# Performance work log

Hardware: AMD Instinct MI355X
Metric: run time of the kernel (lower is better)

## Reference

```python
"""Two layers of a bidirectional hybrid encoder trunk with parallel gated token mixers.

Each layer has three sub-layers. Each sub-layer is pre-RMSNorm, adaLN-modulated by the
per-sequence conditioning vector c, and added back through a gated residual:
  1. half-step SwiGLU FFN (macaron, residual weight 1/2)
  2. parallel token mixing. One combined input projection is partitioned into
       A: dense GQA with per-head q/k RMSNorm and 2-D axial rotary positions,
          computed over 128-query blocks
       B: windowed GQA (|t - s| <= 128) with a learned per-head sink logit and the
          shared T5 relative-position bias, computed in banded blocks
       C: multi-head latent attention (low-rank q / kv, decoupled rotary key)
          plus three per-channel sigmoid gates.
     Each branch is projected to D_MODEL, the branches are merged by their gates,
     and one output projection follows.
  3. half-step SwiGLU FFN (macaron, residual weight 1/2)
A final RMSNorm is applied after the last layer.

Inputs : x (BATCH, SEQ, D_MODEL) float32, c (BATCH, D_MODEL) float32, plus per-layer
         parameters stacked on a leading DEPTH axis and one shared T5 bias table.
Output : (BATCH, SEQ, D_MODEL).
"""
import math
import jax, jax.numpy as jnp
from jax import lax

D_MODEL = 1024
BATCH = 32
SEQ = 2048
DEPTH = 2

HEAD_DIM = 64
A_HEADS = 6
A_KV_HEADS = 2
B_HEADS = 6
B_KV_HEADS = 2
C_HEADS = 4
C_Q_RANK = 256
C_KV_RANK = 128
C_NOPE_DIM = 64
C_ROPE_DIM = 32
C_V_DIM = 64
C_QK_DIM = C_NOPE_DIM + C_ROPE_DIM
D_FF = 2816
GRID_W = 64
Q_BLOCK = 128
WINDOW = 128
NUM_BUCKETS = 32
MAX_DISTANCE = 128
ROPE_THETA = 10000.0
ADA_CHUNKS = 9
EPS = 1e-6
NEG_INF = -1e30

A_Q_W = A_HEADS * HEAD_DIM
A_KV_W = A_KV_HEADS * HEAD_DIM
B_Q_W = B_HEADS * HEAD_DIM
B_KV_W = B_KV_HEADS * HEAD_DIM
IN_SIZES = (A_Q_W, A_KV_W, A_KV_W, B_Q_W, B_KV_W, B_KV_W,
            C_Q_RANK, C_KV_RANK, C_ROPE_DIM, D_MODEL, D_MODEL, D_MODEL)
IN_COLS = (A_Q_W + 2 * A_KV_W + B_Q_W + 2 * B_KV_W
           + C_Q_RANK + C_KV_RANK + C_ROPE_DIM + 3 * D_MODEL)


def rms_norm(x, g):
    xf = x.astype(jnp.float32)
    y = xf * lax.rsqrt(jnp.mean(xf * xf, axis=-1, keepdims=True) + EPS)
    return (y * g.astype(jnp.float32)).astype(x.dtype)


def modulate(h, shift, scale):
    return h * (1.0 + scale[:, None, :]) + shift[:, None, :]


def swiglu(h, w_gu, w_down):
    gate, up = jnp.split(h @ w_gu, 2, axis=-1)
    return (jax.nn.silu(gate) * up) @ w_down


def split_cols(y, sizes):
    out, off = [], 0
    for s in sizes:
        out.append(y[..., off:off + s])
        off += s
    return out


def rope_angles(pos, dim):
    inv = ROPE_THETA ** (-jnp.arange(0, dim, 2, dtype=jnp.float32) / dim)
    ang = pos.astype(jnp.float32)[:, None] * inv[None, :]
    return jnp.cos(ang), jnp.sin(ang)


def apply_rope(x, cos, sin):
    half = x.shape[-1] // 2
    xf = x.astype(jnp.float32)
    x1, x2 = xf[..., :half], xf[..., half:]
    cos, sin = cos[:, None, :], sin[:, None, :]
    return jnp.concatenate([x1 * cos - x2 * sin, x1 * sin + x2 * cos], axis=-1).astype(x.dtype)


def axial_rope(x, row_cs, col_cs):
    half = x.shape[-1] // 2
    return jnp.concatenate([apply_rope(x[..., :half], *row_cs),
                            apply_rope(x[..., half:], *col_cs)], axis=-1)


def t5_bucket(rel):
    nb = NUM_BUCKETS // 2
    max_exact = nb // 2
    ret = jnp.where(rel > 0, nb, 0)
    n = jnp.abs(rel)
    large = max_exact + (jnp.log(jnp.maximum(n, 1).astype(jnp.float32) / max_exact)
                         / math.log(MAX_DISTANCE / max_exact) * (nb - max_exact)).astype(jnp.int32)
    large = jnp.minimum(large, nb - 1)
    return ret + jnp.where(n < max_exact, n, large)


def window_bias_mask(rel_bias, seq):
    nblk = seq // Q_BLOCK
    r = jnp.arange(Q_BLOCK)[:, None]
    j = jnp.arange(3 * Q_BLOCK)[None, :]
    rel = j - Q_BLOCK - r
    bias = rel_bias[t5_bucket(rel)].astype(jnp.float32)
    bias = jnp.transpose(bias, (2, 0, 1)).reshape(B_KV_HEADS, B_HEADS // B_KV_HEADS, Q_BLOCK, 3 * Q_BLOCK)
    kpos = jnp.arange(nblk)[:, None, None] * Q_BLOCK - Q_BLOCK + j[None]
    mask = (jnp.abs(rel) <= WINDOW)[None] & (kpos >= 0) & (kpos < seq)
    return bias, mask


def dense_attention(q, k, v, scale):
    b, s, kh, g, dq = q.shape
    nblk = s // Q_BLOCK
    qb = jnp.moveaxis(q.reshape(b, nblk, Q_BLOCK, kh, g, dq), 1, 0)

    def one_block(qi):
        logits = jnp.einsum('bqkgd,bskd->bkgqs', qi, k).astype(jnp.float32) * scale
        p = jax.nn.softmax(logits, axis=-1).astype(v.dtype)
        return jnp.einsum('bkgqs,bskd->bqkgd', p, v)

    out = jnp.moveaxis(lax.map(one_block, qb), 0, 1)
    return out.reshape(b, s, kh * g * v.shape[-1])


def window_attention(q, k, v, bias, mask, sink, scale):
    b, s, kh, g, d = q.shape
    nblk = s // Q_BLOCK
    qb = q.reshape(b, nblk, Q_BLOCK, kh, g, d)

    def band(a):
        pad = jnp.pad(a, ((0, 0), (Q_BLOCK, Q_BLOCK), (0, 0), (0, 0)))
        pb = pad.reshape(b, nblk + 2, Q_BLOCK, kh, a.shape[-1])
        return jnp.concatenate([pb[:, :-2], pb[:, 1:-1], pb[:, 2:]], axis=2)

    kb, vb = band(k), band(v)
    logits = jnp.einsum('bnqkgd,bnskd->bnkgqs', qb, kb).astype(jnp.float32) * scale + bias[None, None]
    logits = jnp.where(mask[None, :, None, None], logits, NEG_INF)
    sink_col = jnp.broadcast_to(sink.astype(jnp.float32).reshape(1, 1, kh, g, 1, 1),
                                logits.shape[:-1] + (1,))
    p = jax.nn.softmax(jnp.concatenate([logits, sink_col], axis=-1), axis=-1)[..., :-1]
    out = jnp.einsum('bnkgqs,bnskd->bnqkgd', p.astype(v.dtype), vb)
    return out.reshape(b, s, kh * g * d)


def token_mix(h, w_in, a_q_norm, a_k_norm, b_sink, c_q_lat_norm, c_w_q_up, c_kv_lat_norm,
              c_w_kv_up, w_br_a, w_br_b, w_br_c, w_out, row_cs, col_cs, seq_cs, win_bias, win_mask):
    b, s, _ = h.shape
    (aq, ak, av, bq, bk, bv, cq_lat, ckv_lat, ck_rope,
     gate_a, gate_b, gate_c) = split_cols(h @ w_in, IN_SIZES)

    qa = axial_rope(rms_norm(aq.reshape(b, s, A_HEADS, HEAD_DIM), a_q_norm), row_cs, col_cs)
    ka = axial_rope(rms_norm(ak.reshape(b, s, A_KV_HEADS, HEAD_DIM), a_k_norm), row_cs, col_cs)
    va = av.reshape(b, s, A_KV_HEADS, HEAD_DIM)
    qa = qa.reshape(b, s, A_KV_HEADS, A_HEADS // A_KV_HEADS, HEAD_DIM)
    o_a = dense_attention(qa, ka, va, HEAD_DIM ** -0.5)

    qb = bq.reshape(b, s, B_KV_HEADS, B_HEADS // B_KV_HEADS, HEAD_DIM)
    kb = bk.reshape(b, s, B_KV_HEADS, HEAD_DIM)
    vb = bv.reshape(b, s, B_KV_HEADS, HEAD_DIM)
    o_b = window_attention(qb, kb, vb, win_bias, win_mask, b_sink, HEAD_DIM ** -0.5)

    qc = (rms_norm(cq_lat, c_q_lat_norm) @ c_w_q_up).reshape(b, s, C_HEADS, C_QK_DIM)
    qc_nope, qc_rope = qc[..., :C_NOPE_DIM], apply_rope(qc[..., C_NOPE_DIM:], *seq_cs)
    kv = (rms_norm(ckv_lat, c_kv_lat_norm) @ c_w_kv_up).reshape(b, s, C_HEADS, C_NOPE_DIM + C_V_DIM)
    kc_nope, vc = kv[..., :C_NOPE_DIM], kv[..., C_NOPE_DIM:]
    kc_rope = jnp.broadcast_to(apply_rope(ck_rope[:, :, None, :], *seq_cs), (b, s, C_HEADS, C_ROPE_DIM))
    qc_full = jnp.concatenate([qc_nope, qc_rope], axis=-1).reshape(b, s, C_HEADS, 1, C_QK_DIM)
    kc_full = jnp.concatenate([kc_nope, kc_rope], axis=-1)
    o_c = dense_attention(qc_full, kc_full, vc, C_QK_DIM ** -0.5)

    merged = (jax.nn.sigmoid(gate_a) * (o_a @ w_br_a)
              + jax.nn.sigmoid(gate_b) * (o_b @ w_br_b)
              + jax.nn.sigmoid(gate_c) * (o_c @ w_br_c))
    return merged @ w_out


def setup_inputs(seed: int = 0) -> dict:
    key = jax.random.key(seed)
    ks = jax.random.split(key, 32)
    L, D = DEPTH, D_MODEL

    def nrm(k, shape, scale):
        return jax.random.normal(k, shape, jnp.float32) * scale

    def gain(k, shape):
        return 1.0 + 0.05 * jax.random.normal(k, shape, jnp.float32)

    return {
        'x': nrm(ks[0], (BATCH, SEQ, D), 1.0),
        'c': nrm(ks[1], (BATCH, D), 1.0),
        'ada_w': nrm(ks[2], (L, D, ADA_CHUNKS * D), 0.5 * D ** -0.5),
        'ada_b': nrm(ks[3], (L, ADA_CHUNKS * D), 0.02),
        'norm_ffn1': gain(ks[4], (L, D)),
        'ffn1_w_gu': nrm(ks[5], (L, D, 2 * D_FF), D ** -0.5),
        'ffn1_w_down': nrm(ks[6], (L, D_FF, D), D_FF ** -0.5),
        'norm_mix': gain(ks[7], (L, D)),
        'w_in': nrm(ks[8], (L, D, IN_COLS), D ** -0.5),
        'a_q_norm': gain(ks[9], (L, HEAD_DIM)),
        'a_k_norm': gain(ks[10], (L, HEAD_DIM)),
        'b_sink': nrm(ks[11], (L, B_HEADS), 1.0),
        'rel_bias': nrm(ks[12], (NUM_BUCKETS, B_HEADS), 0.5),
        'c_q_lat_norm': gain(ks[13], (L, C_Q_RANK)),
        'c_w_q_up': nrm(ks[14], (L, C_Q_RANK, C_HEADS * C_QK_DIM), C_Q_RANK ** -0.5),
        'c_kv_lat_norm': gain(ks[15], (L, C_KV_RANK)),
        'c_w_kv_up': nrm(ks[16], (L, C_KV_RANK, C_HEADS * (C_NOPE_DIM + C_V_DIM)), C_KV_RANK ** -0.5),
        'w_br_a': nrm(ks[17], (L, A_Q_W, D), A_Q_W ** -0.5),
        'w_br_b': nrm(ks[18], (L, B_Q_W, D), B_Q_W ** -0.5),
        'w_br_c': nrm(ks[19], (L, C_HEADS * C_V_DIM, D), (C_HEADS * C_V_DIM) ** -0.5),
        'w_out': nrm(ks[20], (L, D, D), D ** -0.5),
        'norm_ffn2': gain(ks[21], (L, D)),
        'ffn2_w_gu': nrm(ks[22], (L, D, 2 * D_FF), D ** -0.5),
        'ffn2_w_down': nrm(ks[23], (L, D_FF, D), D_FF ** -0.5),
        'final_norm': gain(ks[24], (D,)),
    }


def reference(x, c, ada_w, ada_b, norm_ffn1, ffn1_w_gu, ffn1_w_down, norm_mix, w_in,
              a_q_norm, a_k_norm, b_sink, rel_bias, c_q_lat_norm, c_w_q_up, c_kv_lat_norm,
              c_w_kv_up, w_br_a, w_br_b, w_br_c, w_out, norm_ffn2, ffn2_w_gu, ffn2_w_down,
              final_norm):
    b, s, _ = x.shape
    rows = s // GRID_W
    t = jnp.arange(s)
    row_pos = jnp.repeat(jnp.arange(rows), GRID_W)
    col_pos = jnp.tile(jnp.arange(GRID_W), rows)
    row_cs = rope_angles(row_pos, HEAD_DIM // 2)
    col_cs = rope_angles(col_pos, HEAD_DIM // 2)
    seq_cs = rope_angles(t, C_ROPE_DIM)
    win_bias, win_mask = window_bias_mask(rel_bias, s)
    cond = jax.nn.silu(c)

    for l in range(DEPTH):
        mods = cond @ ada_w[l] + ada_b[l]
        sh1, sc1, g1, sh2, sc2, g2, sh3, sc3, g3 = jnp.split(mods, ADA_CHUNKS, axis=-1)

        h = modulate(rms_norm(x, norm_ffn1[l]), sh1, sc1)
        x = x + 0.5 * g1[:, None, :] * swiglu(h, ffn1_w_gu[l], ffn1_w_down[l])

        h = modulate(rms_norm(x, norm_mix[l]), sh2, sc2)
        x = x + g2[:, None, :] * token_mix(
            h, w_in[l], a_q_norm[l], a_k_norm[l], b_sink[l], c_q_lat_norm[l], c_w_q_up[l],
            c_kv_lat_norm[l], c_w_kv_up[l], w_br_a[l], w_br_b[l], w_br_c[l], w_out[l],
            row_cs, col_cs, seq_cs, win_bias, win_mask)

        h = modulate(rms_norm(x, norm_ffn2[l]), sh3, sc3)
        x = x + 0.5 * g3[:, None, :] * swiglu(h, ffn2_w_gu[l], ffn2_w_down[l])

    return rms_norm(x, final_norm)
```

## Files before the change

### kernel.hip

```cpp
#include <hip/hip_runtime.h>
#include <hip/hip_cooperative_groups.h>
#include <hip/hip_bf16.h>
#include <cstdio>
#include <cstdint>
#include <cmath>
namespace cg = cooperative_groups;
#define GL(T, p) (*(const __attribute__((address_space(1))) T*)(p))
#define GS(T, p) (*(__attribute__((address_space(1))) T*)(p))
#define GLB(T, base, boff) (*(const __attribute__((address_space(1))) T*)((const __attribute__((address_space(1))) char*)(base) + (unsigned)(boff)))
#define GSB(T, base, boff) (*(__attribute__((address_space(1))) T*)((__attribute__((address_space(1))) char*)(base) + (unsigned)(boff)))
__device__ __forceinline__ int lautid() { int t = threadIdx.x; asm volatile("" : "+v"(t)); return t; }
namespace pg8 {
#define PG8_LAS __attribute__((address_space(3)))
typedef unsigned short bf16_t;
typedef short bf16x8 __attribute__((ext_vector_type(8)));
typedef float f32x4 __attribute__((ext_vector_type(4)));
typedef unsigned u32x4 __attribute__((ext_vector_type(4)));
constexpr int BM = 256, BK = 64, HALF = 128, HTB = HALF * BK * 2  , STAGE_BYTES = 8 * HTB, NXCD = 8, WGM = 8;

__host__ __device__ __forceinline__ int lds_byte(int r, int c) { const int st = (r >> 4) * 2 + (c >> 5), rr = r & 15, cc = c & 31, ob = rr * 64 + cc * 2; return st * 1024 + (ob ^ (((ob >> 9) & 1) << 5)); }
__host__ __device__ __forceinline__ void stage_rc(int b, int& R, int& C) { const int st = b / 1024, sb = b % 1024, swz = sb ^ (((sb >> 9) & 1) << 5); R = (st >> 1) * 16 + swz / 64; C = (st & 1) * 32 + (swz % 64) / 2; }
__host__ __device__ __forceinline__ int perm32(int rho) { const int n = rho >> 4, i = rho & 15; return 8 * (i >> 2) + 4 * n + (i & 3); }

struct Unit { int pm, pn, k0, nt, br; };
// ... 172 lines not shown
            }
    }
};
struct EpiRes {
    static constexpr bool PERM = false, AFTER_DRAIN = false;
    const float* base; float* out; const float* gate; bf16_t* AP; const float* gain; const float* sc; float* rowss; PG8_LAS unsigned char* stg; float gscale; int pad;
    __device__ __forceinline__ void operator()(const f32x4 (&acc)[2][2][4][2], const Unit& u, int wr, int wc, int fr, int fq) const {
        typedef unsigned u32x2 __attribute__((ext_vector_type(2)));
        const unsigned row0 = u.pm * BM + wr * 64 + fr, b = u.pm >> 3, col0 = u.pn * BM + wc * 32 + 4 * fq;
        const int lane = fq * 16 + fr, r8 = lane >> 3, c8 = lane & 7;
        PG8_LAS float* st = (PG8_LAS float*)(stg + (wr * 4 + wc) * 2304);
        f32x4 gv[2][2], mu2[2];
#pragma unroll
        for (int bj = 0; bj < 2; ++bj) {
#pragma unroll
            for (int n = 0; n < 2; ++n) gv[bj][n] = GLB(f32x4, gate, (b * NMOD + col0 + bj * HALF + n * 16) * 4u) * gscale;
            const unsigned cb2 = u.pn * BM + bj * HALF + wc * 32 + 4 * c8;
            if (AP) mu2[bj] = GLB(f32x4, gain, cb2 * 4u) * (GLB(f32x4, sc, (b * NMOD + cb2) * 4u) + 1.0f); else mu2[bj] = (f32x4){0.f, 0.f, 0.f, 0.f};
        }
#pragma unroll
        for (int ai = 0; ai < 2; ++ai) {
            f32x4 xb[4][2][2];
#pragma unroll
            for (int m = 0; m < 4; ++m)
#pragma unroll
                for (int bj = 0; bj < 2; ++bj)
#pragma unroll
                    for (int n = 0; n < 2; ++n) xb[m][bj][n] = GLB(f32x4, base, ((row0 + ai * HALF + m * 16) * DM + col0 + bj * HALF + n * 16) * 4u);
#pragma unroll
            for (int m = 0; m < 4; ++m) {
                const unsigned row = row0 + ai * HALF + m * 16, rowb = u.pm * BM + wr * 64 + ai * HALF + m * 16; float ss = 0.f;
#pragma unroll
                for (int bj = 0; bj < 2; ++bj) {
#pragma unroll
                    for (int n = 0; n < 2; ++n) { const f32x4 x = xb[m][bj][n] + gv[bj][n] * acc[ai][bj][m][n];
                        ss += (x[0] * x[0] + x[1] * x[1]) + (x[2] * x[2] + x[3] * x[3]);
                        *(PG8_LAS f32x4*)(st + fr * 36 + n * 16 + fq * 4) = x; }
                    asm volatile("s_waitcnt lgkmcnt(0)" ::: "memory");
#pragma unroll
                    for (int h = 0; h < 2; ++h) { const f32x4 v = *(const PG8_LAS f32x4*)(st + (h * 8 + r8) * 36 + c8 * 4);
                        const unsigned off = (rowb + h * 8 + r8) * DM + u.pn * BM + bj * HALF + wc * 32 + 4 * c8;
                        GSB(f32x4, out, off * 4u) = v;
                        if (AP) { const f32x4 y = v * mu2[bj]; u32x2 w; w.x = cvt_pk_bf16(y[0], y[1]); w.y = cvt_pk_bf16(y[2], y[3]); GSB(u32x2, AP, off * 2u) = w; } }
                    asm volatile("s_waitcnt lgkmcnt(0)" ::: "memory");
                }
                ss += __shfl_xor(ss, 16); ss += __shfl_xor(ss, 32);
                if (fq == 0) GSB(float, rowss, (row * 16 + u.pn * 4 + wc) * 4u) = ss;
            }
        }
    }
};
struct EpiIn {
    static constexpr bool PERM = true, AFTER_DRAIN = false;
    bf16_t* YS; bf16_t* YG; const float* rowss; const float* shW;
    __device__ __forceinline__ void operator()(const f32x4 (&acc)[2][2][4][2], const Unit& u, int wr, int wc, int fr, int fq) const {
        const int row0 = u.pm * BM + wr * 64 + fr, b = u.pm >> 3;
        float rs[2][4]; load_rstd(rowss, row0, rs);
        if (u.pn >= 7) {
#pragma unroll
            for (int bj = 0; bj < 2; ++bj) {
                const int cb = u.pn * BM + bj * HALF, col = cb + wc * 32 + 8 * fq, gc = cb - NYS;
                f32x4 sh[2];
#pragma unroll
                for (int n = 0; n < 2; ++n) sh[n] = GL(f32x4, shW + (size_t)b * NIN + col + 4 * n);
                bf16_t* dst = YG + (size_t)(gc >> 10) * ((size_t)MTOK * DM) + (gc & 1023) + wc * 32 + 8 * fq;
#pragma unroll
                for (int ai = 0; ai < 2; ++ai)
#pragma unroll
                    for (int m = 0; m < 4; ++m) {
                        const float r = rs[ai][m]; float h[8];
#pragma unroll
                        for (int n = 0; n < 2; ++n) { const f32x4 v = acc[ai][bj][m][n] * r + sh[n];
#pragma unroll
                            for (int j = 0; j < 4; ++j) h[4 * n + j] = fsigmoid(v[j]); }
                        u32x4 w; w.x = cvt_pk_bf16(h[0], h[1]); w.y = cvt_pk_bf16(h[2], h[3]); w.z = cvt_pk_bf16(h[4], h[5]); w.w = cvt_pk_bf16(h[6], h[7]);
                        GS(u32x4, dst + (size_t)(row0 + ai * HALF + m * 16) * DM) = w;
                    }
            }
        } else {
#pragma unroll
            for (int bj = 0; bj < 2; ++bj) {
                const int cb = u.pn * BM + bj * HALF, col = cb + wc * 32 + 8 * fq;
                f32x4 sh[2];
#pragma unroll
                for (int n = 0; n < 2; ++n) sh[n] = GL(f32x4, shW + (size_t)b * NIN + col + 4 * n);
                const float scale = (cb >= 640 && cb < 1024) ? C2A : 1.0f;
                bf16_t* dst = YS + col;
#pragma unroll
                for (int ai = 0; ai < 2; ++ai)
#pragma unroll
                    for (int m = 0; m < 4; ++m) {
                        const float r = rs[ai][m];
                        const f32x4 v0 = (acc[ai][bj][m][0] * r + sh[0]) * scale, v1 = (acc[ai][bj][m][1] * r + sh[1]) * scale;
                        u32x4 w; w.x = cvt_pk_bf16(v0[0], v0[1]); w.y = cvt_pk_bf16(v0[2], v0[3]); w.z = cvt_pk_bf16(v1[0], v1[1]); w.w = cvt_pk_bf16(v1[2], v1[3]);
                        GS(u32x4, dst + (size_t)(row0 + ai * HALF + m * 16) * NYS) = w;
                    }
            }
        }
    }
};
struct EpiQup {
    static constexpr bool PERM = false, AFTER_DRAIN = false;
    bf16_t* QC; const float* cs; const float* sn;
    __device__ __forceinline__ void operator()(const f32x4 (&acc)[2][2][4][2], const Unit& u, int wr, int wc, int fr, int fq) const {
        typedef unsigned u32x2 __attribute__((ext_vector_type(2)));
        const int row0 = u.pm * BM + wr * 64 + fr;
#pragma unroll
        for (int bj = 0; bj < 2; ++bj) {
            const int cb = u.pn * BM + bj * HALF + wc * 32;
            if (cb >= 384) continue;
            const bool rope = (cb % 96) == 64;
#pragma unroll
            for (int ai = 0; ai < 2; ++ai)
#pragma unroll
                for (int m = 0; m < 4; ++m) {
                    const int row = row0 + ai * HALF + m * 16, t = row & (SEQ - 1);
                    f32x4 x0 = acc[ai][bj][m][0], x1 = acc[ai][bj][m][1];
                    if (rope) { const f32x4 c = GL(f32x4, cs + t * 16 + 4 * fq), s = GL(f32x4, sn + t * 16 + 4 * fq);
                        const f32x4 y0 = x0 * c - x1 * s, y1 = x0 * s + x1 * c; x0 = y0; x1 = y1; }
                    x0 = x0 * C2C; x1 = x1 * C2C;
                    u32x2 w0, w1; w0.x = cvt_pk_bf16(x0[0], x0[1]); w0.y = cvt_pk_bf16(x0[2], x0[3]); w1.x = cvt_pk_bf16(x1[0], x1[1]); w1.y = cvt_pk_bf16(x1[2], x1[3]);
                    bf16_t* d = QC + (size_t)row * 384 + cb + 4 * fq;
                    *(u32x2*)d = w0; GS(u32x2, d + 16) = w1;
                }
        }
    }
};
struct EpiPlain {
    static constexpr bool PERM = true, AFTER_DRAIN = false;
    bf16_t* O; int ldc;
    __device__ __forceinline__ void operator()(const f32x4 (&acc)[2][2][4][2], const Unit& u, int wr, int wc, int fr, int fq) const {
        const int row0 = u.pm * BM + wr * 64 + fr, col0 = u.pn * BM + wc * 32 + 8 * fq;
#pragma unroll
        for (int ai = 0; ai < 2; ++ai)
#pragma unroll
            for (int m = 0; m < 4; ++m)
#pragma unroll
                for (int bj = 0; bj < 2; ++bj) { const f32x4 v0 = acc[ai][bj][m][0], v1 = acc[ai][bj][m][1];
                    u32x4 w; w.x = cvt_pk_bf16(v0[0], v0[1]); w.y = cvt_pk_bf16(v0[2], v0[3]); w.z = cvt_pk_bf16(v1[0], v1[1]); w.w = cvt_pk_bf16(v1[2], v1[3]);
                    GS(u32x4, O + (size_t)(row0 + ai * HALF + m * 16) * ldc + col0 + bj * HALF) = w; asm volatile("" ::: "memory"); }
    }
};
struct EpiBr {
    static constexpr bool PERM = true, AFTER_DRAIN = false;
    bf16_t* YG; float* MG;
    __device__ __forceinline__ void operator()(const f32x4 (&acc)[2][2][4][2], const Unit& u, int wr, int wc, int fr, int fq) const {
        const unsigned row0 = u.pm * BM + wr * 64 + fr, col0 = u.pn * BM + wc * 32 + 8 * fq;
        const bf16_t* G = YG + (size_t)u.br * ((size_t)MTOK * DM);
#pragma unroll
        for (int ai = 0; ai < 2; ++ai) {
            u32x4 gw[4][2], mw[4][2];
// ... 187 lines not shown
constexpr int LDS_BYTES = 155648;
constexpr size_t MiB = 1u << 20;
constexpr size_t WS_MODS = 0;
constexpr size_t WS_SHW = 3 * MiB;
constexpr size_t SHW_L = (size_t)32 * (NGU + NIN + NGU) * 4;
constexpr size_t WS_ROWSS = 8 * MiB;
constexpr size_t WS_RSTD = 13 * MiB;
constexpr size_t WS_CS = 12 * MiB, WS_SN = WS_CS + 131072;
constexpr size_t WS_BIAS = WS_SN + 131072;
constexpr size_t WS_CTL = 15 * MiB, CTL_BYTES = 16384;
constexpr size_t WS_W = 16 * MiB, W_LAYER = 48 * MiB;
constexpr size_t W_GU1 = 0, W_DN1 = 11 * MiB, W_GU2 = W_DN1 + 5632 * 1024, W_DN2 = W_GU2 + 11 * MiB, W_IN = 33 * MiB, W_QUP = W_IN + (size_t)NIN * 1024 * 2, W_KVUP = W_QUP + 262144, W_BR = 43 * MiB, W_OUT = 45 * MiB;
constexpr size_t WS_AP = 112 * MiB;
constexpr size_t WS_YS = 240 * MiB;
constexpr size_t WS_QC = 464 * MiB;
constexpr size_t WS_KVC = 512 * MiB;
constexpr size_t WS_YG = 576 * MiB;
constexpr size_t WS_H = 240 * MiB;
constexpr size_t WS_MG = 240 * MiB;
constexpr size_t WS_END = 960 * MiB;
static_assert(W_DN2 + 5632 * 1024 <= W_IN && W_KVUP + 131072 <= W_BR && W_OUT + 2 * MiB <= W_LAYER && WS_W + 2 * W_LAYER <= WS_AP, "weight map");
static_assert(WS_H + (size_t)MTOK * FF * 2 <= WS_YG + 3 * (size_t)MTOK * DM * 2 && WS_MG + (size_t)MTOK * DM * 4 <= WS_KVC && WS_SHW + 2 * SHW_L <= WS_ROWSS, "ws map");

struct Args { const float* in[25]; float* out; unsigned char* ws; };
__device__ __forceinline__ int lauint(int k) { asm volatile("" : "+s"(k)); return k; }
__device__ __forceinline__ unsigned char* lau(unsigned char* p) { asm volatile("" : "+s"(p)); return p; }

__device__ __forceinline__ unsigned f2bf(float f) { unsigned u = __builtin_bit_cast(unsigned, f); return (u + 0x7fffu + ((u >> 16) & 1u)) >> 16; }
__device__ __forceinline__ unsigned pk2(float lo, float hi) { return f2bf(lo) | (f2bf(hi) << 16); }
__device__ __forceinline__ float bflo(unsigned w) { return __uint_as_float(w << 16); }
__device__ __forceinline__ float bfhi(unsigned w) { return __uint_as_float(w & 0xffff0000u); }
__device__ __forceinline__ float wave_sum(float v) {
#pragma unroll
    for (int o = 1; o < 64; o <<= 1) v += __shfl_xor(v, o);
    return v;
}
__device__ __forceinline__ void tr_item(const float* W, int N, int k0, int n0, bf16* WT, int ldk, int drow0, int dk0, const float* kscale, LAS float* scr, int lane) {
#pragma unroll
    for (int i = 0; i < 32; ++i) { const int kk = 2 * i + (lane >> 5); float v = W[(size_t)(k0 + kk) * N + n0 + (lane & 31)]; if (kscale) v *= kscale[k0 + kk]; scr[kk * 33 + (lane & 31)] = v; }
    asm volatile("s_waitcnt lgkmcnt(0)" ::: "memory");
    const int c = lane & 7;
#pragma unroll
    for (int j = 0; j < 4; ++j) { const int n = (lane >> 3) + 8 * j; const LAS float* s = scr + (8 * c) * 33 + n;
        v4u o; o.x = pk2(s[0 * 33], s[1 * 33]); o.y = pk2(s[2 * 33], s[3 * 33]); o.z = pk2(s[4 * 33], s[5 * 33]); o.w = pk2(s[6 * 33], s[7 * 33]);
        GS(v4u, WT + (size_t)(drow0 + n) * ldk + dk0 + k0 + 8 * c) = o; }
    asm volatile("s_waitcnt lgkmcnt(0)" ::: "memory");
}
__device__ __forceinline__ void tr_matrix(const float* W, int K, int N, bf16* WT, int ldk, int dk0, int remap, const float* kscale, LAS float* scr, int lane, int gw, int NGW) {
    const int nblk = N / 32, items = (K / 64) * nblk;
    for (int it = gw; it < items; it += NGW) {
        const int kb = it / nblk, nb = it - kb * nblk, n0 = nb * 32;
        int dr = n0;
        if (remap == 1) dr = (n0 < FF) ? (n0 / 128) * 256 + (n0 % 128) : ((n0 - FF) / 128) * 256 + 128 + ((n0 - FF) % 128);
        else if (remap == 2) dr = (n0 < 1696) ? n0 : n0 + 96;
        tr_item(W, N, kb * 64, n0, WT, ldk, dr, dk0, kscale, scr, lane);
    }
}
__device__ __forceinline__ void sg_item(const float* in, int in_stride, bool do_silu, const float* W, int N, int n0, float* out, int out_stride, int dcol0, const float* bias, int lane) {
    const int i = lane & 31, hi = lane >> 5;
    f32x16 acc = f32x16{};
    const float* ip = in + (size_t)i * in_stride + 4 * hi;
    const float* wp = W + (size_t)(4 * hi) * N + n0 + i;
#pragma unroll 4
    for (int k0 = 0; k0 < 1024; k0 += 8) {
        f32x4 a = GL(f32x4, ip + k0);
        if (do_silu) { a[0] = a[0] / (1.0f + __expf(-a[0])); a[1] = a[1] / (1.0f + __expf(-a[1])); a[2] = a[2] / (1.0f + __expf(-a[2])); a[3] = a[3] / (1.0f + __expf(-a[3])); }
        const float b0 = wp[(size_t)(k0 + 0) * N], b1 = wp[(size_t)(k0 + 1) * N], b2 = wp[(size_t)(k0 + 2) * N], b3 = wp[(size_t)(k0 + 3) * N];
        acc = __builtin_amdgcn_mfma_f32_32x32x2f32(a[0], b0, acc, 0, 0, 0);
        acc = __builtin_amdgcn_mfma_f32_32x32x2f32(a[1], b1, acc, 0, 0, 0);
        acc = __builtin_amdgcn_mfma_f32_32x32x2f32(a[2], b2, acc, 0, 0, 0);
        acc = __builtin_amdgcn_mfma_f32_32x32x2f32(a[3], b3, acc, 0, 0, 0);
    }
    const float bv = bias ? bias[n0 + i] : 0.f;
#pragma unroll
    for (int r = 0; r < 16; ++r) { const int b = (r & 3) + 8 * (r >> 2) + 4 * hi; out[(size_t)b * out_stride + dcol0 + i] = acc[r] + bv; }
}
__device__ __forceinline__ void sincos_d(float af, float& sv, float& cv) {
    const double a = (double)af; const double kq = rint(a * 0.63661977236758134308); const double r = (a - kq * 1.57079632679489655800) - kq * 6.123233995736766e-17;
    const double r2 = r * r;
    const double s = r * (1.0 - r2 * (1.0 / 6.0 - r2 * (1.0 / 120.0 - r2 * (1.0 / 5040.0 - r2 * (1.0 / 362880.0 - r2 * (1.0 / 39916800.0 - r2 * (1.0 / 6227020800.0 - r2 * (1.0 / 1307674368000.0))))))));
    const double c = 1.0 - r2 * (0.5 - r2 * (1.0 / 24.0 - r2 * (1.0 / 720.0 - r2 * (1.0 / 40320.0 - r2 * (1.0 / 3628800.0 - r2 * (1.0 / 479001600.0 - r2 * (1.0 / 87178291200.0 - r2 * (1.0 / 20922789888000.0))))))));
    const int q = ((int)kq) & 3;
    const double ss = (q == 0) ? s : (q == 1) ? c : (q == 2) ? -s : -c;
    const double cc = (q == 0) ? c : (q == 1) ? -s : (q == 2) ? -c : s;
    sv = (float)ss; cv = (float)cc;
}
#define XB_TMO      128
#define XB_XCNT(j)  (256  + 64 * (j))
#define XB_XSUB(j)  (1280 + 64 * (j))
#define XB_XGEN(j)  (2304 + 64 * (j))
#define XB_TOP      3328
#define XB_TOPGEN   3392
#define XCD_BAR_WORDS 3456
#define XB_SPIN_CAP (1u << 18)

__device__ __forceinline__ unsigned xb_ld(unsigned* p)              { return __hip_atomic_load(p, __ATOMIC_RELAXED, __HIP_MEMORY_SCOPE_AGENT); }
__device__ __forceinline__ unsigned xb_add(unsigned* p, unsigned v) { return __hip_atomic_fetch_add(p, v, __ATOMIC_RELAXED, __HIP_MEMORY_SCOPE_AGENT); }
__device__ __forceinline__ unsigned xb_xcc_id() { return (unsigned)__builtin_amdgcn_s_getreg((3 << 11) | 20) & 0xFu; }
#define XB_SPIN(cond, bar) do { unsigned _sp = 0; while (cond) { __builtin_amdgcn_s_sleep(1); \
    if ((++_sp & 255u) == 0u) { if (xb_ld(&(bar)[XB_TMO])) break; if (_sp > XB_SPIN_CAP) { atomicAdd(&(bar)[XB_TMO], 1u); break; } } } } while (0)

struct XcdBarrier {
    unsigned* bar; unsigned x;
    volatile LAS unsigned* st;
};

__device__ __forceinline__ XcdBarrier xcd_barrier_post(unsigned* bar, volatile LAS unsigned* st) {
// ... 40 lines not shown
            __builtin_amdgcn_fence(__ATOMIC_ACQUIRE, "agent");
            asm volatile("s_waitcnt vmcnt(0)" ::: "memory");
        }
    }
    __syncthreads();
}

#ifndef PHMASK
#define PHMASK 0x1FFF
#endif
#define PH_ON(k) (((PHMASK) >> (k)) & 1)
#define INP(k) (args.in[lauint(k)])
__global__ void __launch_bounds__(NWAVES * 64, 2) mega_fwd(Args args) {
    extern __shared__ __attribute__((aligned(16))) unsigned char lds[];
    cg::grid_group grid = cg::this_grid();
    const int G = gridDim.x, bx = blockIdx.x;
    const int vcu = (G % 8 == 0) ? (bx % 8) * (G / 8) + bx / 8 : bx;
    const int NGW = G * NWAVES;
    volatile LAS unsigned* MISC = (volatile LAS unsigned*)((LAS unsigned char*)lds + 131072 + 320);
    if (threadIdx.x < 32) MISC[threadIdx.x] = 0u;
    __syncthreads();
    XcdBarrier xbar = xcd_barrier_post((unsigned*)(args.ws + WS_CTL), MISC + 8);
#define GRID_BAR() do { XcdBarrier bb_ = xbar; bb_.bar = (unsigned*)lau((unsigned char*)bb_.bar); bb_.x = (unsigned)lauint((int)bb_.x); xcd_barrier(bb_); } while (0)
#define PTRS const int tid = lautid(), lane = tid & 63, wave = __builtin_amdgcn_readfirstlane(tid >> 6), gw = vcu * NWAVES + wave; (void)lane; (void)gw; unsigned char* ws = lau(args.ws); float* X = (float*)lau((unsigned char*)args.out); (void)X; \
    float* mods = (float*)(ws + WS_MODS); float* rowss = (float*)(ws + WS_ROWSS); float* rstdv = (float*)(ws + WS_RSTD); (void)rstdv; float* cs = (float*)(ws + WS_CS); float* sn = (float*)(ws + WS_SN); float* biasT = (float*)(ws + WS_BIAS); \
    bf16* AP = (bf16*)(ws + WS_AP); bf16* YS = (bf16*)(ws + WS_YS); bf16* QC = (bf16*)(ws + WS_QC); bf16* KVC = (bf16*)(ws + WS_KVC); bf16* YG = (bf16*)(ws + WS_YG); bf16* HB = (bf16*)(ws + WS_H); float* MG = (float*)(ws + WS_MG); \
    (void)mods; (void)rowss; (void)cs; (void)sn; (void)biasT; (void)AP; (void)YS; (void)QC; (void)KVC; (void)YG; (void)HB; (void)MG; \
    unsigned char* wl = ws + WS_W + (size_t)l * W_LAYER; const float* ml = mods + (size_t)l * NB * NMOD; const float* shw = (const float*)(ws + WS_SHW + (size_t)l * SHW_L); (void)wl; (void)ml; (void)shw;
    LAS unsigned char* ldsl = (LAS unsigned char*)lds;

    if (PH_ON(0)) {
        const int l = 0; PTRS
        for (int it = gw; it < 2 * (NMOD / 32); it += NGW) { const int l = it / (NMOD / 32), n0 = (it % (NMOD / 32)) * 32;
            sg_item(INP(1), DM, true, INP(2) + (size_t)l * DM * NMOD, NMOD, n0, mods + (size_t)l * NB * NMOD, NMOD, n0, INP(3) + (size_t)l * NMOD, lane); }
        for (int e = bx * 512 + tid; e < 2048 * 16; e += G * 512) { const int p = e >> 4, i = e & 15; const float inv = powf(10000.0f, -(float)(2 * i) / 32.0f); const float ang = (float)p * inv; float s, c; sincos_d(ang, s, c); cs[e] = c; sn[e] = s; }
        for (int e = bx * 512 + tid; e < 6 * 257; e += G * 512) { const int h = e / 257, idx = e % 257, rel = idx - 128, n = rel < 0 ? -rel : rel;
            int bk = rel > 0 ? 16 : 0; if (n < 8) bk += n; else { int lg = 31 - __clz(n * n); int large = 2 + lg; if (large > 15) large = 15; bk += large; }
            biasT[h * 260 + idx] = INP(12)[bk * 6 + h] * LOG2E; }
        LAS float* scr = (LAS float*)(ldsl + wave * 16384);
#pragma unroll 1
        for (int l2 = 0; l2 < 2; ++l2) { const int l = l2;
            unsigned char* wl = ws + WS_W + (size_t)l * W_LAYER;
            tr_matrix(INP(5) + (size_t)l * DM * NGU, DM, NGU, (bf16*)(wl + W_GU1), DM, 0, 1, nullptr, scr, lane, gw, NGW);
            tr_matrix(INP(6) + (size_t)l * FF * DM, FF, DM, (bf16*)(wl + W_DN1), FF, 0, 0, nullptr, scr, lane, gw, NGW);
            tr_matrix(INP(22) + (size_t)l * DM * NGU, DM, NGU, (bf16*)(wl + W_GU2), DM, 0, 1, nullptr, scr, lane, gw, NGW);
            tr_matrix(INP(23) + (size_t)l * FF * DM, FF, DM, (bf16*)(wl + W_DN2), FF, 0, 0, nullptr, scr, lane, gw, NGW);
            tr_matrix(INP(8) + (size_t)l * DM * 4768, DM, 4768, (bf16*)(wl + W_IN), DM, 0, 2, nullptr, scr, lane, gw, NGW);
            tr_matrix(INP(14) + (size_t)l * 256 * 384, 256, 384, (bf16*)(wl + W_QUP), 256, 0, 0, INP(13) + l * 256, scr, lane, gw, NGW);
            tr_matrix(INP(16) + (size_t)l * 128 * 512, 128, 512, (bf16*)(wl + W_KVUP), 128, 0, 0, INP(15) + l * 128, scr, lane, gw, NGW);
            tr_matrix(INP(17) + (size_t)l * 384 * DM, 384, DM, (bf16*)(wl + W_BR), DM, 0, 0, nullptr, scr, lane, gw, NGW);
            tr_matrix(INP(18) + (size_t)l * 384 * DM, 384, DM, (bf16*)(wl + W_BR), DM, 384, 0, nullptr, scr, lane, gw, NGW);
            tr_matrix(INP(19) + (size_t)l * 256 * DM, 256, DM, (bf16*)(wl + W_BR), DM, 768, 0, nullptr, scr, lane, gw, NGW);
            tr_matrix(INP(20) + (size_t)l * DM * DM, DM, DM, (bf16*)(wl + W_OUT), DM, 0, 0, nullptr, scr, lane, gw, NGW);
            for (int e = bx * 512 + tid; e < 96 * 1024 / 8; e += G * 512) ((v4u*)(wl + W_IN + (size_t)1696 * 1024 * 2))[e] = (v4u){0u, 0u, 0u, 0u};
            for (int e = bx * 512 + tid; e < 128 * 256 / 8; e += G * 512) ((v4u*)(wl + W_QUP + (size_t)384 * 256 * 2))[e] = (v4u){0u, 0u, 0u, 0u};
        }
    }
    grid.sync();
    if (PH_ON(1)) {
        const int l = 0; PTRS
#pragma unroll 1
        for (int l2 = 0; l2 < 2; ++l2) { const int l = l2;
            float* shw = (float*)(ws + WS_SHW + (size_t)l * SHW_L); const float* ml = mods + (size_t)l * NB * NMOD;
            for (int it = gw; it < (NGU + 4768 + NGU) / 32; it += NGW) {
                int n0 = it * 32;
                if (n0 < NGU) { const int dr = (n0 < FF) ? (n0 / 128) * 256 + (n0 % 128) : ((n0 - FF) / 128) * 256 + 128 + ((n0 - FF) % 128);
                    sg_item(ml + 0 * DM, NMOD, false, INP(5) + (size_t)l * DM * NGU, NGU, n0, shw, NGU, dr, nullptr, lane); continue; }
                n0 -= NGU;
                if (n0 < 4768) { const int dr = (n0 < 1696) ? n0 : n0 + 96;
                    sg_item(ml + 3 * DM, NMOD, false, INP(8) + (size_t)l * DM * 4768, 4768, n0, shw + 32 * NGU, NIN, dr, nullptr, lane); continue; }
                n0 -= 4768;
                { const int dr = (n0 < FF) ? (n0 / 128) * 256 + (n0 % 128) : ((n0 - FF) / 128) * 256 + 128 + ((n0 - FF) % 128);
                    sg_item(ml + 6 * DM, NMOD, false, INP(22) + (size_t)l * DM * NGU, NGU, n0, shw + 32 * NGU + 32 * NIN, NGU, dr, nullptr, lane); }
            }
        }
        const float* gain = INP(4);
#pragma unroll 2
        for (int m = gw; m < MTOK; m += NGW) {
            const int b = m >> 11; const f32x4* xr = (const f32x4*)(INP(0) + (size_t)m * DM) + lane; const float* scp = mods + (size_t)b * NMOD + 1 * DM;
            f32x4 v[4]; float s = 0.f;
#pragma unroll
            for (int j = 0; j < 4; ++j) { v[j] = xr[64 * j]; s += (v[j][0] * v[j][0] + v[j][1] * v[j][1]) + (v[j][2] * v[j][2] + v[j][3] * v[j][3]); }
            s = wave_sum(s);
            if (lane < 16) rowss[(size_t)m * 16 + lane] = lane == 0 ? s : 0.f;
            unsigned long long* o8 = (unsigned long long*)(AP + (size_t)m * DM) + lane;
#pragma unroll
            for (int j = 0; j < 4; ++j) { const int col = 4 * lane + 256 * j; const f32x4 g = GL(f32x4, gain + col), sc = GL(f32x4, scp + col); const f32x4 y = v[j] * g * (sc + 1.0f);
                o8[64 * j] = (unsigned long long)pk2(y[0], y[1]) | ((unsigned long long)pk2(y[2], y[3]) << 32); }
        }
    }
    GRID_BAR();

#pragma unroll 1
    for (int ph = 0; ph < 26; ++ph) {
        const int l = ph >= 13 ? 1 : 0, k = ph - 13 * l, f = k >= 10 ? 1 : 0;
        if ((k == 0 || k == 3 || k == 10) && PH_ON(12)) { PTRS  for (int row = bx * 512 + tid; row < MTOK; row += G * 512) { const f32x4 a = GL(f32x4, rowss + (size_t)row * 16), b = GL(f32x4, rowss + (size_t)row * 16 + 4), c = GL(f32x4, rowss + (size_t)row * 16 + 8), d = GL(f32x4, rowss + (size_t)row * 16 + 12); const float sq = ((a[0] + a[1]) + (a[2] + a[3])) + ((b[0] + b[1]) + (b[2] + b[3])) + ((c[0] + c[1]) + (c[2] + c[3])) + ((d[0] + d[1]) + (d[2] + d[3])); rstdv[row] = 1.0f / sqrtf(sq * (1.0f / 1024.0f) + EPS); } }
        {
            {
                if (k == 4 && PH_ON(2)) { PTRS   pg8::Gemm g{AP, (const bf16*)(wl + W_IN), DM, DM}; pg8::Order S; S.init(MTOK, NIN, G, bx, DM / 64, 0);
                  pg8::EpiIn E{YS, YG, rstdv, shw + 32 * NGU};
                  pg8::gemm_phase<pg8::EpiIn, pg8::Order, true, true>(ldsl, g, S, E); }
                if (k == 5 && PH_ON(3)) { PTRS
                    const float* gq = INP(9) + l * 64; const float* gk = INP(10) + l * 64;
#pragma unroll 2
                    for (int m = gw; m < MTOK; m += NGW) {
                        const int t = m & (SEQ - 1), rp = t >> 6, cp = t & 63;
                        bf16* yr = YS + (size_t)m * NYS;
                        const v4u w1 = GL(v4u, yr + lane * 8), w2 = GL(v4u, yr + 1280 + lane * 8);
                        { float v[8] = {bflo(w1.x), bfhi(w1.x), bflo(w1.y), bfhi(w1.y), bflo(w1.z), bfhi(w1.z), bflo(w1.w), bfhi(w1.w)};
                          const int hh = lane >> 3, j = lane & 7;
                          float ss = 0.f;
#pragma unroll
                          for (int e = 0; e < 8; ++e) ss += v[e] * v[e];
                          ss += __shfl_xor(ss, 1); ss += __shfl_xor(ss, 2); ss += __shfl_xor(ss, 4);
                          const float rstd = 1.0f / sqrtf(ss * (1.0f / 64.0f) + EPS);
                          const float* gp = (hh < 6 ? gq : gk) + j * 8;
                          const int pos = (j < 4) ? rp : cp; const float* cp_ = cs + pos * 16 + (j & 1) * 8; const float* sp_ = sn + pos * 16 + (j & 1) * 8;
                          const float osc = hh < 6 ? C2A : 1.0f; float o[8];
#pragma unroll
                          for (int e = 0; e < 8; ++e) { const float a = v[e] * rstd * gp[e]; const float pa = __shfl_xor(a, 2); const float c = cp_[e], s = sp_[e];
                              o[e] = ((j & 2) == 0 ? a * c - pa * s : pa * s + a * c) * osc; }
                          v4u ow; ow.x = pk2(o[0], o[1]); ow.y = pk2(o[2], o[3]); ow.z = pk2(o[4], o[5]); ow.w = pk2(o[6], o[7]);
                          GS(v4u, yr + lane * 8) = ow; }
                        { float v[8] = {bflo(w2.x), bfhi(w2.x), bflo(w2.y), bfhi(w2.y), bflo(w2.z), bfhi(w2.z), bflo(w2.w), bfhi(w2.w)};
                          float ss = 0.f;
#pragma unroll
                          for (int e = 0; e < 8; ++e) ss += v[e] * v[e];
                          ss += __shfl_xor(ss, 1); ss += __shfl_xor(ss, 2); ss += __shfl_xor(ss, 4); ss += __shfl_xor(ss, 8);
                          const float s32 = ss + __shfl_xor(ss, 16);
                          const float rstd = lane < 32 ? 1.0f / sqrtf(s32 * (1.0f / 256.0f) + EPS) : 1.0f / sqrtf(ss * (1.0f / 128.0f) + EPS);
                          const int j = lane & 3; const float* cp_ = cs + t * 16 + (j & 1) * 8; const float* sp_ = sn + t * 16 + (j & 1) * 8;
                          float o[8];
#pragma unroll
                          for (int e = 0; e < 8; ++e) { const float pa = __shfl_xor(v[e], 2); const float c = cp_[e], s = sp_[e];
                              o[e] = lane < 48 ? v[e] * rstd : ((j & 2) == 0 ? v[e] * c - pa * s : pa * s + v[e] * c); }
                          v4u ow; ow.x = pk2(o[0], o[1]); ow.y = pk2(o[2], o[3]); ow.z = pk2(o[4], o[5]); ow.w = pk2(o[6], o[7]);
                          if (lane < 52) GS(v4u, yr + 1280 + lane * 8) = ow; }
                    }
                }
                if (k == 6 && PH_ON(4)) { PTRS  pg8::Gemm g{YS + 1280, (const bf16*)(wl + W_QUP), NYS, 256}; pg8::Order S; S.init(MTOK, 512, G, bx, 4, 0);
                  pg8::EpiQup E{QC, cs, sn};
                  pg8::gemm_phase<pg8::EpiQup, pg8::Order, true, true>(ldsl, g, S, E); }
                if (k == 6 && PH_ON(5)) { PTRS  pg8::Gemm g{YS + 1536, (const bf16*)(wl + W_KVUP), NYS, 128}; pg8::Order S; S.init(MTOK, 512, G, bx, 2, 0);
                  pg8::EpiPlain E{KVC, 512};
                  pg8::gemm_phase<pg8::EpiPlain, pg8::Order, true, true>(ldsl, g, S, E); }
#ifndef ATT_REP
#define ATT_REP 1
#endif
                for (int rep = 0; rep < ATT_REP; ++rep) if (k == 7 && PH_ON(6)) { PTRS
                    const int b = vcu >> 3, jj = vcu & 7; const size_t r0 = (size_t)b * SEQ;
#pragma unroll 1
                    for (int i = 0; i < 6; ++i) { const int e = (jj & 3) * 6 + i, h = (jj >> 2) * 3 + (e >> 3), qb = e & 7, kvh = jj >> 2;
                        att::Desc d{YS + r0 * NYS + h * 64, NYS, YS + r0 * NYS + 384 + kvh * 64, NYS, nullptr, 0, YS + r0 * NYS + 512 + kvh * 64, NYS, AP + r0 * DM + h * 64, DM};
// ... 68 lines not shown
```

Before: 8.935 ms.

## Stage input-projection epilogue through LDS for row-contiguous coalesced stores

The input-projection GEMM epilogue now writes each wave's bf16 results into a per-wave LDS staging buffer and reads them back so that each lane stores a full 16-byte chunk of contiguous 64-column rows. The previous per-lane scattered 16-byte writes across strided rows are replaced with more coalesced global stores. To make the wave's columns contiguous, the transposed W_IN weight rows are permuted within each 256-column block and the zero-padding rows are relocated to match. This adds LDS round-trips and waitcnt barriers per fragment and relies on the new column remapping staying consistent with every downstream consumer.

Result: no change. 8.895 ms (-0.4%).

```diff
diff --git a/kernel.hip b/kernel.hip
--- a/kernel.hip
+++ b/kernel.hip
@@ -248,51 +248,46 @@
 };
 struct EpiIn {
     static constexpr bool PERM = true, AFTER_DRAIN = false;
-    bf16_t* YS; bf16_t* YG; const float* rowss; const float* shW;
+    bf16_t* YS; bf16_t* YG; const float* rowss; const float* shW; PG8_LAS unsigned char* stg;
     __device__ __forceinline__ void operator()(const f32x4 (&acc)[2][2][4][2], const Unit& u, int wr, int wc, int fr, int fq) const {
         const int row0 = u.pm * BM + wr * 64 + fr, b = u.pm >> 3;
+        const int lane = fq * 16 + fr, r8 = lane >> 3, c8 = lane & 7;
+        PG8_LAS unsigned char* st = stg + (wr * 4 + wc) * 2304;
         float rs[2][4]; load_rstd(rowss, row0, rs);
-        if (u.pn >= 7) {
-#pragma unroll
-            for (int bj = 0; bj < 2; ++bj) {
-                const int cb = u.pn * BM + bj * HALF, col = cb + wc * 32 + 8 * fq, gc = cb - NYS;
-                f32x4 sh[2];
-#pragma unroll
-                for (int n = 0; n < 2; ++n) sh[n] = GL(f32x4, shW + (size_t)b * NIN + col + 4 * n);
-                bf16_t* dst = YG + (size_t)(gc >> 10) * ((size_t)MTOK * DM) + (gc & 1023) + wc * 32 + 8 * fq;
-#pragma unroll
-                for (int ai = 0; ai < 2; ++ai)
-#pragma unroll
-                    for (int m = 0; m < 4; ++m) {
-                        const float r = rs[ai][m]; float h[8];
-#pragma unroll
-                        for (int n = 0; n < 2; ++n) { const f32x4 v = acc[ai][bj][m][n] * r + sh[n];
-#pragma unroll
-                            for (int j = 0; j < 4; ++j) h[4 * n + j] = fsigmoid(v[j]); }
-                        u32x4 w; w.x = cvt_pk_bf16(h[0], h[1]); w.y = cvt_pk_bf16(h[2], h[3]); w.z = cvt_pk_bf16(h[4], h[5]); w.w = cvt_pk_bf16(h[6], h[7]);
-                        GS(u32x4, dst + (size_t)(row0 + ai * HALF + m * 16) * DM) = w;
-                    }
-            }
-        } else {
-#pragma unroll
-            for (int bj = 0; bj < 2; ++bj) {
-                const int cb = u.pn * BM + bj * HALF, col = cb + wc * 32 + 8 * fq;
-                f32x4 sh[2];
-#pragma unroll
-                for (int n = 0; n < 2; ++n) sh[n] = GL(f32x4, shW + (size_t)b * NIN + col + 4 * n);
-                const float scale = (cb >= 640 && cb < 1024) ? C2A : 1.0f;
-                bf16_t* dst = YS + col;
-#pragma unroll
-                for (int ai = 0; ai < 2; ++ai)
-#pragma unroll
-                    for (int m = 0; m < 4; ++m) {
-                        const float r = rs[ai][m];
-                        const f32x4 v0 = (acc[ai][bj][m][0] * r + sh[0]) * scale, v1 = (acc[ai][bj][m][1] * r + sh[1]) * scale;
-                        u32x4 w; w.x = cvt_pk_bf16(v0[0], v0[1]); w.y = cvt_pk_bf16(v0[2], v0[3]); w.z = cvt_pk_bf16(v1[0], v1[1]); w.w = cvt_pk_bf16(v1[2], v1[3]);
-                        GS(u32x4, dst + (size_t)(row0 + ai * HALF + m * 16) * NYS) = w;
-                    }
-            }
-        }
+        const bool gates = u.pn >= 7;
+        f32x4 sh[2][2]; float scale[2];
+#pragma unroll
+        for (int bj = 0; bj < 2; ++bj) { const int cg = u.pn * BM + 64 * wc + 32 * bj;
+            scale[bj] = (!gates && cg >= 640 && cg < 1024) ? C2A : 1.0f;
+#pragma unroll
+            for (int n = 0; n < 2; ++n) sh[bj][n] = GL(f32x4, shW + (size_t)b * NIN + cg + 8 * fq + 4 * n); }
+        bf16_t* dst; unsigned ld;
+        if (gates) { dst = YG + (size_t)((u.pn - 7) >> 2) * ((size_t)MTOK * DM) + ((u.pn - 7) & 3) * BM + 64 * wc + 8 * c8; ld = DM; }
+        else { dst = YS + u.pn * BM + 64 * wc + 8 * c8; ld = NYS; }
+        const unsigned rowa = u.pm * BM + wr * 64;
+        if (gates) body<true>(acc, rs, sh, scale, st, dst, ld, rowa, fr, fq, r8, c8); else body<false>(acc, rs, sh, scale, st, dst, ld, rowa, fr, fq, r8, c8);
+    }
+    template <bool GATES> __device__ __forceinline__ void body(const f32x4 (&acc)[2][2][4][2], const float (&rs)[2][4], const f32x4 (&sh)[2][2], const float (&scale)[2], PG8_LAS unsigned char* st,
+                                                                bf16_t* dst, unsigned ld, unsigned rowa, int fr, int fq, int r8, int c8) const {
+#pragma unroll
+        for (int ai = 0; ai < 2; ++ai)
+#pragma unroll
+            for (int m = 0; m < 4; ++m) {
+                const float r = rs[ai][m];
+#pragma unroll
+                for (int bj = 0; bj < 2; ++bj) { float h[8];
+#pragma unroll
+                    for (int n = 0; n < 2; ++n) { const f32x4 v = acc[ai][bj][m][n] * r + sh[bj][n];
+#pragma unroll
+                        for (int j = 0; j < 4; ++j) h[4 * n + j] = GATES ? fsigmoid(v[j]) : v[j] * scale[bj]; }
+                    u32x4 w; w.x = cvt_pk_bf16(h[0], h[1]); w.y = cvt_pk_bf16(h[2], h[3]); w.z = cvt_pk_bf16(h[4], h[5]); w.w = cvt_pk_bf16(h[6], h[7]);
+                    *(PG8_LAS u32x4*)(st + fr * 144 + bj * 64 + fq * 16) = w; }
+                asm volatile("s_waitcnt lgkmcnt(0)" ::: "memory");
+#pragma unroll
+                for (int h2 = 0; h2 < 2; ++h2) { const u32x4 w = *(const PG8_LAS u32x4*)(st + (h2 * 8 + r8) * 144 + c8 * 16);
+                    GS(u32x4, dst + (size_t)(rowa + ai * HALF + m * 16 + h2 * 8 + r8) * ld) = w; }
+                asm volatile("s_waitcnt lgkmcnt(0)" ::: "memory");
+            }
     }
 };
 struct EpiQup {
@@ -586,7 +581,7 @@
         const int kb = it / nblk, nb = it - kb * nblk, n0 = nb * 32;
         int dr = n0;
         if (remap == 1) dr = (n0 < FF) ? (n0 / 128) * 256 + (n0 % 128) : ((n0 - FF) / 128) * 256 + 128 + ((n0 - FF) % 128);
-        else if (remap == 2) dr = (n0 < 1696) ? n0 : n0 + 96;
+        else if (remap == 2) { dr = (n0 < 1696) ? n0 : n0 + 96; const int c = dr & 255; dr = (dr & ~255) + 128 * ((c & 63) >> 5) + 32 * (c >> 6); }
         tr_item(W, N, kb * 64, n0, WT, ldk, dr, dk0, kscale, scr, lane);
     }
 }
@@ -733,7 +728,7 @@
             tr_matrix(INP(18) + (size_t)l * 384 * DM, 384, DM, (bf16*)(wl + W_BR), DM, 384, 0, nullptr, scr, lane, gw, NGW);
             tr_matrix(INP(19) + (size_t)l * 256 * DM, 256, DM, (bf16*)(wl + W_BR), DM, 768, 0, nullptr, scr, lane, gw, NGW);
             tr_matrix(INP(20) + (size_t)l * DM * DM, DM, DM, (bf16*)(wl + W_OUT), DM, 0, 0, nullptr, scr, lane, gw, NGW);
-            for (int e = bx * 512 + tid; e < 96 * 1024 / 8; e += G * 512) ((v4u*)(wl + W_IN + (size_t)1696 * 1024 * 2))[e] = (v4u){0u, 0u, 0u, 0u};
+            for (int e = bx * 512 + tid; e < 96 * 1024 / 8; e += G * 512) { const int rr = e >> 7, r2 = rr < 32 ? 1536 + 96 + rr : 1536 + 192 + (rr - 32); ((v4u*)(wl + W_IN + (size_t)r2 * 1024 * 2))[e & 127] = (v4u){0u, 0u, 0u, 0u}; }
             for (int e = bx * 512 + tid; e < 128 * 256 / 8; e += G * 512) ((v4u*)(wl + W_QUP + (size_t)384 * 256 * 2))[e] = (v4u){0u, 0u, 0u, 0u};
         }
     }
@@ -779,7 +774,7 @@
         {
             {
                 if (k == 4 && PH_ON(2)) { PTRS   pg8::Gemm g{AP, (const bf16*)(wl + W_IN), DM, DM}; pg8::Order S; S.init(MTOK, NIN, G, bx, DM / 64, 0);
-                  pg8::EpiIn E{YS, YG, rstdv, shw + 32 * NGU};
+                  pg8::EpiIn E{YS, YG, rstdv, shw + 32 * NGU, ldsl + 131072 + 1024};
                   pg8::gemm_phase<pg8::EpiIn, pg8::Order, true, true>(ldsl, g, S, E); }
                 if (k == 5 && PH_ON(3)) { PTRS
                     const float* gq = INP(9) + l * 64; const float* gk = INP(10) + l * 64;
```
